# Optimization experiments

Hardware: AMD Instinct MI355X
Metric: run time of the kernel (lower is better)

## Reference

```python
import math
import jax, jax.numpy as jnp
from jax import lax

D_MODEL = 1024
BATCH = 4
SEQ = 4096
DEPTH = 2
DEC_BATCH = 8
DEC_SEQ = 4096

N_META = 16
N_MIXERS = 2
N_GDN_LAYERS = (DEPTH + 1) // 2
N_MLA_LAYERS = DEPTH // 2
NORM_EPS = 1e-6

GDN_HEADS = 8
GDN_DK = 128
GDN_DV = 256
GDN_CONV = 5
GDN_CHUNK = 64
GDN_QK_WIDTH = GDN_HEADS * GDN_DK
GDN_V_WIDTH = GDN_HEADS * GDN_DV
GDN_CONV_CH = 2 * GDN_QK_WIDTH + GDN_V_WIDTH
GDN_IN = GDN_CONV_CH + GDN_V_WIDTH + 4 * GDN_HEADS

MLA_HEADS = 16
MLA_Q_LORA = 512
MLA_KV_LORA = 256
MLA_NOPE = 128
MLA_ROPE = 64
MLA_DQK = MLA_NOPE + MLA_ROPE
MLA_DV = 128
MLA_V_WIDTH = MLA_HEADS * MLA_DV
MLA_IN = MLA_Q_LORA + MLA_KV_LORA + MLA_ROPE + MLA_V_WIDTH
ROPE_THETA = 10000.0
Q_BLOCK = 128


def _rmsnorm(x, g):
    xf = x.astype(jnp.float32)
    y = xf * lax.rsqrt(jnp.mean(xf * xf, axis=-1, keepdims=True) + NORM_EPS)
    return (y * g.astype(jnp.float32)).astype(x.dtype)


def _l2norm(x):
    xf = x.astype(jnp.float32)
    return xf * lax.rsqrt(jnp.sum(xf * xf, axis=-1, keepdims=True) + NORM_EPS)


def _gated_delta_chunked(q, k, v, beta, g):
    B, T, H, DK = q.shape
    DV = v.shape[-1]
    C = GDN_CHUNK
    N = T // C

    def blk(t):
        t = jnp.moveaxis(t, 2, 1)
        return t.reshape((B, H, N, C) + t.shape[3:])

    q, k, v, beta, g = blk(q), blk(k), blk(v), blk(beta), blk(g)
    gc = jnp.cumsum(g, axis=-1)
    gl = gc[..., -1]
    diff = gc[..., :, None] - gc[..., None, :]
    idx = jnp.arange(C)
    strict = idx[:, None] > idx[None, :]
    incl = idx[:, None] >= idx[None, :]
    decay_strict = jnp.exp(jnp.where(strict, diff, -jnp.inf))
    decay_incl = jnp.exp(jnp.where(incl, diff, -jnp.inf))
    kb = k * beta[..., None]
    a = jnp.einsum('bhnid,bhnjd->bhnij', kb, k) * decay_strict + jnp.eye(C, dtype=q.dtype)
    rhs = jnp.concatenate([v * beta[..., None], kb * jnp.exp(gc)[..., None]], axis=-1)
    sol = lax.linalg.triangular_solve(a, rhs, left_side=True, lower=True, unit_diagonal=True)
    u, w = sol[..., :DV], sol[..., DV:]
    attn = jnp.einsum('bhnid,bhnjd->bhnij', q, k) * decay_incl
    qg = q * jnp.exp(gc)[..., None]
    kd = k * jnp.exp(gl[..., None] - gc)[..., None]

    def step(S, inp):
        qg_c, w_c, u_c, kd_c, attn_c, gl_c = inp
        v_new = u_c - jnp.einsum('bhcd,bhde->bhce', w_c, S)
        o = jnp.einsum('bhcd,bhde->bhce', qg_c, S) + jnp.einsum('bhij,bhje->bhie', attn_c, v_new)
        S = S * jnp.exp(gl_c)[..., None, None] + jnp.einsum('bhcd,bhce->bhde', kd_c, v_new)
        return S, o

    xs = (jnp.moveaxis(qg, 2, 0), jnp.moveaxis(w, 2, 0), jnp.moveaxis(u, 2, 0),
          jnp.moveaxis(kd, 2, 0), jnp.moveaxis(attn, 2, 0), jnp.moveaxis(gl, 2, 0))
    S0 = jnp.zeros((B, H, DK, DV), q.dtype)
    _, o = lax.scan(step, S0, xs)
    o = jnp.moveaxis(o, 0, 2).reshape(B, H, T, DV)
    return jnp.moveaxis(o, 1, 2)


def _pad_seq(t, front, back):
    return jnp.pad(t, ((0, 0), (front, back)) + ((0, 0),) * (t.ndim - 2))


def _bidir_gated_delta(q, k, v, beta, g):
    L = q.shape[1]
    P = (-N_META) % GDN_CHUNK
    fwd = _gated_delta_chunked(_pad_seq(q, P, 0), _pad_seq(k, P, 0), _pad_seq(v, P, 0),
                               _pad_seq(beta[:, :, 0], P, 0), _pad_seq(g[:, :, 0], P, 0))[:, P:]
    qr, kr, vr = jnp.flip(q, 1), jnp.flip(k, 1), jnp.flip(v, 1)
    br, grv = jnp.flip(beta[:, :, 1], 1), jnp.flip(g[:, :, 1], 1)
    bwd = _gated_delta_chunked(_pad_seq(qr, 0, P), _pad_seq(kr, 0, P), _pad_seq(vr, 0, P),
                               _pad_seq(br, 0, P), _pad_seq(grv, 0, P))[:, :L]
    return fwd + jnp.flip(bwd, 1)


def _gdn_mixer(h, w_in, conv_w, a_log, dt_bias, o_norm_g, w_out):
    B, L, _ = h.shape
    proj = h @ w_in
    qkv = proj[..., :GDN_CONV_CH]
    z = proj[..., GDN_CONV_CH:GDN_CONV_CH + GDN_V_WIDTH]
    ba = proj[..., GDN_CONV_CH + GDN_V_WIDTH:].reshape(B, L, 2, 2, GDN_HEADS)
    half = GDN_CONV // 2
    qkv_p = jnp.pad(qkv, ((0, 0), (half, half), (0, 0)))
    conv = qkv_p[:, 0:L] * conv_w[0]
    for j in range(1, GDN_CONV):
        conv = conv + qkv_p[:, j:j + L] * conv_w[j]
    qkv = jax.nn.silu(conv)
    q = _l2norm(qkv[..., :GDN_QK_WIDTH].reshape(B, L, GDN_HEADS, GDN_DK)) * (GDN_DK ** -0.5)
    k = _l2norm(qkv[..., GDN_QK_WIDTH:2 * GDN_QK_WIDTH].reshape(B, L, GDN_HEADS, GDN_DK))
    v = qkv[..., 2 * GDN_QK_WIDTH:].reshape(B, L, GDN_HEADS, GDN_DV).astype(jnp.float32)
    beta = jax.nn.sigmoid(ba[:, :, 0].astype(jnp.float32))
    g = -jnp.exp(a_log.astype(jnp.float32)) * jax.nn.softplus(
        ba[:, :, 1].astype(jnp.float32) + dt_bias.astype(jnp.float32))
    o = _bidir_gated_delta(q, k, v, beta, g)
    o = _rmsnorm(o, o_norm_g).astype(h.dtype)
    y = o.reshape(B, L, GDN_V_WIDTH) * jax.nn.silu(z)
    return y @ w_out


def _rope(x, cos, sin):
    r = x.shape[-1] // 2
    x1, x2 = x[..., :r], x[..., r:]
    return jnp.concatenate([x1 * cos - x2 * sin, x2 * cos + x1 * sin], axis=-1).astype(x.dtype)


def _block_attention(q, k, v):
    B, L, H, Dq = q.shape
    nb = -(-L // Q_BLOCK)
    qp = _pad_seq(q, 0, nb * Q_BLOCK - L)
    qb = jnp.moveaxis(qp.reshape(B, nb, Q_BLOCK, H, Dq), 1, 0)
    scale = Dq ** -0.5

    def one(qblk):
        s = jnp.einsum('bqhd,bkhd->bhqk', qblk, k, preferred_element_type=jnp.float32) * scale
        p = jax.nn.softmax(s, axis=-1)
        return jnp.einsum('bhqk,bkhd->bqhd', p.astype(v.dtype), v)

    o = lax.map(one, qb)
    return jnp.moveaxis(o, 0, 1).reshape(B, nb * Q_BLOCK, H, v.shape[-1])[:, :L]


def _mla_mixer(h, w_in, q_norm_g, kv_norm_g, w_uq, w_ukv, qk_q_g, qk_k_g, w_out):
    B, L, _ = h.shape
    proj = h @ w_in
    o1 = MLA_Q_LORA
    o2 = o1 + MLA_KV_LORA
    o3 = o2 + MLA_ROPE
    cq = _rmsnorm(proj[..., :o1], q_norm_g)
    ckv = _rmsnorm(proj[..., o1:o2], kv_norm_g)
    k_pe = proj[..., o2:o3]
    z = proj[..., o3:]
    q = (cq @ w_uq).reshape(B, L, MLA_HEADS, MLA_DQK)
    kv = (ckv @ w_ukv).reshape(B, L, MLA_HEADS, MLA_NOPE + MLA_DV)
    k_nope, v = kv[..., :MLA_NOPE], kv[..., MLA_NOPE:]
    k = jnp.concatenate([k_nope, jnp.broadcast_to(k_pe[:, :, None, :], (B, L, MLA_HEADS, MLA_ROPE))], axis=-1)
    q = _rmsnorm(q, qk_q_g)
    k = _rmsnorm(k, qk_k_g)
    pos = jnp.arange(L, dtype=jnp.float32)
    inv = ROPE_THETA ** (-jnp.arange(0, MLA_ROPE, 2, dtype=jnp.float32) / MLA_ROPE)
    ang = pos[:, None] * inv[None, :]
    cos = jnp.cos(ang)[:, None, :]
    sin = jnp.sin(ang)[:, None, :]
    q = jnp.concatenate([q[..., :MLA_NOPE], _rope(q[..., MLA_NOPE:], cos, sin)], axis=-1)
    k = jnp.concatenate([k[..., :MLA_NOPE], _rope(k[..., MLA_NOPE:], cos, sin)], axis=-1)
    o = _block_attention(q, k, v)
    y = o.reshape(B, L, MLA_V_WIDTH) * jax.nn.silu(z)
    return y @ w_out


def _trunk(x, meta_tokens, ln_g, gdn_w_in, gdn_conv_w, gdn_a_log, gdn_dt_bias, gdn_o_norm_g, gdn_w_out,
           mla_w_in, mla_q_norm_g, mla_kv_norm_g, mla_w_uq, mla_w_ukv, mla_qk_q_g, mla_qk_k_g, mla_w_out):
    B = x.shape[0]
    meta = jnp.broadcast_to(meta_tokens[None].astype(x.dtype), (B, N_META, D_MODEL))
    h = jnp.concatenate([meta, x], axis=1)
    for i in range(DEPTH):
        hn = _rmsnorm(h, ln_g[i])
        j = i // N_MIXERS
        if i % N_MIXERS == 0:
            out = _gdn_mixer(hn, gdn_w_in[j], gdn_conv_w[j], gdn_a_log[j], gdn_dt_bias[j],
                             gdn_o_norm_g[j], gdn_w_out[j])
        else:
            out = _mla_mixer(hn, mla_w_in[j], mla_q_norm_g[j], mla_kv_norm_g[j], mla_w_uq[j],
                             mla_w_ukv[j], mla_qk_q_g[j], mla_qk_k_g[j], mla_w_out[j])
        h = h + out
    return h[:, N_META:]


def setup_inputs(seed: int = 0) -> dict:
    key = jax.random.key(seed)
    ks = jax.random.split(key, 20)
    f32 = jnp.float32

    def nrm(k, shape, scale):
        return jax.random.normal(k, shape, f32) * scale

    def gain(k, shape):
        return 1.0 + 0.02 * jax.random.normal(k, shape, f32)

    dt = jnp.exp(jax.random.uniform(ks[6], (N_GDN_LAYERS, 2, GDN_HEADS), f32,
                                    math.log(0.001), math.log(0.1)))
    dt_bias = dt + jnp.log(-jnp.expm1(-dt))
    a_log = jnp.log(jax.random.uniform(ks[5], (N_GDN_LAYERS, 2, GDN_HEADS), f32, 1.0, 16.0))
    return {
        'x_prompt': nrm(ks[0], (BATCH, SEQ, D_MODEL), 1.0),
        'x_sample': nrm(ks[1], (DEC_BATCH, DEC_SEQ, D_MODEL), 1.0),
        'meta_tokens': nrm(ks[2], (N_META, D_MODEL), 1.0),
        'ln_g': gain(ks[3], (DEPTH, D_MODEL)),
# ... rest of the reference not shown
```

## Files before the change

kernel.hip:

```cpp
#include <hip/hip_runtime.h>
#include <hip/hip_cooperative_groups.h>
#include <cstdio>
#include <cstdint>
namespace cg = cooperative_groups;

typedef unsigned short u16;
typedef __bf16 bf2_t __attribute__((ext_vector_type(2)));
typedef float f2_t __attribute__((ext_vector_type(2)));
using bf16x8 = __attribute__((ext_vector_type(8))) short;
using s16x4  = __attribute__((ext_vector_type(4))) short;
using f32x16 = __attribute__((ext_vector_type(16))) float;
using f32x4  = __attribute__((ext_vector_type(4))) float;
using u32x4  = __attribute__((ext_vector_type(4))) unsigned;
using u32x2  = __attribute__((ext_vector_type(2))) unsigned;
#define DI __device__ __forceinline__
#define SBAR() __builtin_amdgcn_sched_barrier(0)

DI unsigned pk2(float a, float b) { f2_t v = {a, b}; bf2_t r = __builtin_convertvector(v, bf2_t); return __builtin_bit_cast(unsigned, r); }
DI u16 f2bf(float a) { return (u16)(pk2(a, 0.f) & 0xffffu); }
DI float bf2f(u16 v) { return __uint_as_float(((unsigned)v) << 16); }
DI float bflo(unsigned v) { return __uint_as_float(v << 16); }
DI float bfhi(unsigned v) { return __uint_as_float(v & 0xffff0000u); }
DI int otid() { int t = __builtin_amdgcn_workitem_id_x(); asm volatile("" : "+v"(t)); return t; }
DI int crow(int r, int hi) { return (r & 3) + 8 * (r >> 2) + 4 * hi; }
DI float wave_sum(float v) {
#pragma unroll
  for (int m = 32; m >= 1; m >>= 1) v += __shfl_xor(v, m, 64);
  return v;
}
DI float silu(float x) { return x / (1.f + __expf(-x)); }

constexpr int D = 1024, TP = 4160, GS = 4, GR = GS * TP, NGRP = 3, PADR = 48, SEQ = 4096;
constexpr int GIN = 6176, GINP = 6400, MIN_ = 2880, MINP = 2944;
constexpr float EPS = 1e-6f;
constexpr int NCHUNK = 65;

constexpr size_t al256(size_t x) { return (x + 255) / 256 * 256; }
constexpr size_t OFF_WGIN  = 0;
constexpr size_t OFF_WGOUT = OFF_WGIN  + al256((size_t)GINP * 1024 * 2);
constexpr size_t OFF_WMIN  = OFF_WGOUT + al256((size_t)1024 * 2048 * 2);
constexpr size_t OFF_WUQ   = OFF_WMIN  + al256((size_t)MINP * 1024 * 2);
constexpr size_t OFF_WUKV  = OFF_WUQ   + al256((size_t)3072 * 512 * 2);
constexpr size_t OFF_WMOUT = OFF_WUKV  + al256((size_t)4096 * 256 * 2);
constexpr size_t OFF_ROPE  = OFF_WMOUT + al256((size_t)1024 * 2048 * 2);
constexpr size_t OFF_H1M   = OFF_ROPE  + al256((size_t)4112 * 64 * 4);
constexpr size_t OFF_HN    = OFF_H1M   + al256((size_t)12 * 16 * 1024 * 4);
constexpr size_t OFF_Z     = OFF_HN    + al256((size_t)GR * 1024 * 2);
constexpr size_t OFF_R     = OFF_Z     + al256((size_t)GR * 2048 * 2);
constexpr size_t OFF_P     = OFF_R;
constexpr size_t OFF_HALO  = OFF_P     + al256((size_t)GR * 4096 * 2);
constexpr size_t OFF_BA    = OFF_HALO  + al256((size_t)(GR / 64) * 4 * 4096 * 2);
constexpr size_t OFF_SC    = OFF_BA    + al256((size_t)GR * 32 * 4);
constexpr size_t OFF_TQ    = OFF_SC    + al256((size_t)GS * 8 * 2 * TP * 16);
constexpr size_t OFF_KT    = OFF_TQ    + al256((size_t)GS * 8 * 2 * NCHUNK * 16384);
constexpr size_t OFF_OF    = OFF_KT    + al256((size_t)GS * 8 * NCHUNK * 16384);
constexpr size_t OFF_OB    = OFF_OF    + al256((size_t)GR * 2048 * 2);
constexpr size_t END_GDN   = OFF_OB    + al256((size_t)GR * 2048 * 2);
constexpr size_t OFF_CQ    = OFF_R;
constexpr size_t OFF_CKV   = OFF_CQ    + al256((size_t)GR * 512 * 2);
constexpr size_t OFF_KPE   = OFF_CKV   + al256((size_t)GR * 256 * 2);
constexpr size_t OFF_ROWST = OFF_KPE   + al256((size_t)GR * 64 * 4);
constexpr size_t OFF_KPER  = OFF_ROWST + al256((size_t)GR * 4 * 4);
constexpr size_t OFF_QM    = OFF_KPER  + al256((size_t)GR * 64 * 4);
constexpr size_t OFF_KM    = OFF_QM    + al256((size_t)GR * 16 * 192 * 2);
constexpr size_t OFF_VM    = OFF_KM    + al256((size_t)GR * 16 * 192 * 2);
constexpr size_t OFF_Y     = OFF_VM    + al256((size_t)GR * 16 * 128 * 2);
constexpr size_t END_MLA   = OFF_Y     + al256((size_t)GR * 2048 * 2);
constexpr size_t WS_NEED   = END_MLA > END_GDN ? END_MLA : END_GDN;

constexpr int LDS_BYTES = 160 * 1024;

struct Params {
  const float *xp, *xs, *meta, *ln_g, *g_win, *g_conv, *g_alog, *g_dtb, *g_onorm, *g_wout;
  const float *m_win, *m_qn, *m_kvn, *m_wuq, *m_wukv, *m_qg, *m_kg, *m_wout;
  float* out; char* ws;
};

DI const float* h0_row(const Params& p, int sg, int pos) {
  return pos < 16 ? p.meta + (long)pos * D
                  : (sg < 4 ? p.xp + ((long)sg * SEQ + pos - 16) * D : p.xs + ((long)(sg - 4) * SEQ + pos - 16) * D);
}

DI void transpose_cvt(const float* __restrict__ src, u16* __restrict__ dst, int K, int N, int Npad,
                      const float* __restrict__ gain, int gmod, float* lds) {
  const int tid = otid();
  const int tK = K / 64, tN = Npad / 64;
  for (int tile = blockIdx.x; tile < tK * tN; tile += gridDim.x) {
    const int tk = tile % tK, tn = tile / tK;
#pragma unroll
    for (int i = 0; i < 2; ++i) {
      int kk = (tid >> 4) + 32 * i, nn = (tid & 15) * 4;
      int k = tk * 64 + kk, n = tn * 64 + nn;
      float4 v = make_float4(0.f, 0.f, 0.f, 0.f);
      if (n < N) v = *(const float4*)(src + (long)k * N + n);
      float gsc = gain ? gain[k % gmod] : 1.f;
      lds[kk * 65 + nn + 0] = v.x * gsc; lds[kk * 65 + nn + 1] = v.y * gsc;
      lds[kk * 65 + nn + 2] = v.z * gsc; lds[kk * 65 + nn + 3] = v.w * gsc;
    }
    __syncthreads();
    {
      int n = tid >> 3, k8 = (tid & 7) * 8;
      float f[8];
#pragma unroll
      for (int j = 0; j < 8; ++j) f[j] = lds[(k8 + j) * 65 + n];
      u32x4 w = {pk2(f[0], f[1]), pk2(f[2], f[3]), pk2(f[4], f[5]), pk2(f[6], f[7])};
      *(u32x4*)(dst + (long)(tn * 64 + n) * K + tk * 64 + k8) = w;
    }
    __syncthreads();
  }
}

DI void phase_prep(const Params& p, char* lds) {
  float* l = (float*)lds;
  transpose_cvt(p.g_win, (u16*)(p.ws + OFF_WGIN), 1024, GIN, GINP, p.ln_g, 1024, l);
  transpose_cvt(p.g_wout, (u16*)(p.ws + OFF_WGOUT), 2048, 1024, 1024, p.g_onorm, 256, l);
  transpose_cvt(p.m_win, (u16*)(p.ws + OFF_WMIN), 1024, MIN_, MINP, p.ln_g + 1024, 1024, l);
  transpose_cvt(p.m_wuq, (u16*)(p.ws + OFF_WUQ), 512, 3072, 3072, p.m_qn, 512, l);
  transpose_cvt(p.m_wukv, (u16*)(p.ws + OFF_WUKV), 256, 4096, 4096, p.m_kvn, 256, l);
  transpose_cvt(p.m_wout, (u16*)(p.ws + OFF_WMOUT), 2048, 1024, 1024, nullptr, 1, l);
  float* rope = (float*)(p.ws + OFF_ROPE);
  for (int i = blockIdx.x * 512 + otid(); i < 4112 * 32; i += gridDim.x * 512) {
    int pos = i >> 5, j = i & 31;
    float inv = __builtin_amdgcn_exp2f(-(float)j * (13.287712379549449f / 32.f));
    float ang = (float)pos * inv;
    float n = rintf(ang * 0.15915494309189535f);
    float rr = fmaf(-n, 6.28318548202514648f, ang); rr = fmaf(-n, -1.7484555e-7f, rr);
    float s = __sinf(rr), c = __cosf(rr);
    rope[pos * 64 + j] = c; rope[pos * 64 + 32 + j] = s;
  }
}

DI void phase_hn(const Params& p, int g, int layer) {
  const int lane = otid() & 63, wv = otid() >> 6;
  u16* HN = (u16*)(p.ws + OFF_HN);
  const float* h1m = (const float*)(p.ws + OFF_H1M);
  for (int row = blockIdx.x * 8 + wv; row < GR; row += gridDim.x * 8) {
    int seq = row / TP, r = row % TP, pos = r - PADR, sg = g * GS + seq;
    u16* dst = HN + (long)row * D;
    if (pos < 0) {
      u32x2 z = {0u, 0u};
#pragma unroll
      for (int i = 0; i < 4; ++i) *(u32x2*)(dst + i * 256 + lane * 4) = z;
      continue;
    }
    const float* src;
    if (layer == 0) src = h0_row(p, sg, pos);
    else src = pos < 16 ? h1m + ((long)sg * 16 + pos) * D : p.out + ((long)sg * SEQ + pos - 16) * D;
    float4 v[4]; float ss = 0.f;
#pragma unroll
    for (int i = 0; i < 4; ++i) { v[i] = *(const float4*)(src + i * 256 + lane * 4); ss += v[i].x * v[i].x + v[i].y * v[i].y + v[i].z * v[i].z + v[i].w * v[i].w; }
    ss = wave_sum(ss);
    float rs = rsqrtf(ss * (1.f / 1024.f) + EPS);
#pragma unroll
    for (int i = 0; i < 4; ++i) { u32x2 w = {pk2(v[i].x * rs, v[i].y * rs), pk2(v[i].z * rs, v[i].w * rs)}; *(u32x2*)(dst + i * 256 + lane * 4) = w; }
  }
}

template <int WM, int WN, int MT, int NT, class Epi>
DI void gemm_tile(const u16* __restrict__ A, int lda, const u16* __restrict__ Bt, int ldb, int K, int m0, int n0, char* lds, const Epi& epi) {
  constexpr int BM = WM * MT * 32, BN = WN * NT * 32, NA = BM * 8 / 512, NB = BN * 8 / 512;
  static_assert(WM * WN == 8, "8 waves");
  const int tid = otid(), lane = tid & 63, wid = tid >> 6, r32 = lane & 31, hi = lane >> 5;
  const int wm = wid / WN, wn = wid % WN;
  char* As = lds; char* Bs = lds + 2 * BM * 128;
  f32x16 acc[MT][NT];
#pragma unroll
  for (int a = 0; a < MT; ++a)
#pragma unroll
    for (int b = 0; b < NT; ++b)
#pragma unroll
      for (int r = 0; r < 16; ++r) acc[a][b][r] = 0.f;
  u32x4 ra[NA], rb[NB];
  const int nk = K / 64;
#define GLOAD(kt) do { _Pragma("unroll") for (int i = 0; i < NA; ++i) { int q = tid + 512 * i; int row = q >> 3, c = q & 7; \
      ra[i] = *(const u32x4*)(A + (long)(m0 + row) * lda + (kt) * 64 + c * 8); } \
    _Pragma("unroll") for (int i = 0; i < NB; ++i) { int q = tid + 512 * i; int row = q >> 3, c = q & 7; \
      rb[i] = *(const u32x4*)(Bt + (long)(n0 + row) * ldb + (kt) * 64 + c * 8); } } while (0)
#define SWRITE(buf) do { _Pragma("unroll") for (int i = 0; i < NA; ++i) { int q = tid + 512 * i; int row = q >> 3, c = q & 7; \
      *(u32x4*)(As + (buf) * BM * 128 + row * 128 + ((c ^ (row & 7)) << 4)) = ra[i]; } \
    _Pragma("unroll") for (int i = 0; i < NB; ++i) { int q = tid + 512 * i; int row = q >> 3, c = q & 7; \
      *(u32x4*)(Bs + (buf) * BN * 128 + row * 128 + ((c ^ (row & 7)) << 4)) = rb[i]; } } while (0)
  GLOAD(0); SWRITE(0); if (nk > 1) GLOAD(1);
  __syncthreads();
  for (int kt = 0; kt < nk; ++kt) {
    const int cur = kt & 1;
#pragma unroll
    for (int ks = 0; ks < 4; ++ks) {
      bf16x8 af[MT], bfr[NT];
      const int c = ks * 2 + hi;
#pragma unroll
      for (int a = 0; a < MT; ++a) { int row = (wm * MT + a) * 32 + r32; af[a] = *(const bf16x8*)(As + cur * BM * 128 + row * 128 + ((c ^ (row & 7)) << 4)); }
#pragma unroll
      for (int b = 0; b < NT; ++b) { int row = (wn * NT + b) * 32 + r32; bfr[b] = *(const bf16x8*)(Bs + cur * BN * 128 + row * 128 + ((c ^ (row & 7)) << 4)); }
#pragma unroll
      for (int a = 0; a < MT; ++a)
#pragma unroll
        for (int b = 0; b < NT; ++b) acc[a][b] = __builtin_amdgcn_mfma_f32_32x32x16_bf16(af[a], bfr[b], acc[a][b], 0, 0, 0);
    }
    if (kt + 1 < nk) { SWRITE(cur ^ 1); if (kt + 2 < nk) GLOAD(kt + 2); }
    __syncthreads();
  }
#undef GLOAD
#undef SWRITE
  epi(acc, m0 + wm * MT * 32, n0 + wn * NT * 32, lane);
}

struct EpiGin { u16 *P, *HALO, *Z; float* BA;
  DI void operator()(f32x16 (&acc)[2][2], int m0, int n0, int lane) const {
    const int r32 = lane & 31, hi = lane >> 5;
#pragma unroll
    for (int a = 0; a < 2; ++a)
#pragma unroll
      for (int b = 0; b < 2; ++b) {
        const int col = n0 + b * 32 + r32;
#pragma unroll
        for (int r = 0; r < 16; ++r) {
          const int row = m0 + a * 32 + crow(r, hi); const float v = acc[a][b][r];
          if (col < 4096) { u16 bv = f2bf(v); P[(long)row * 4096 + col] = bv; int rm = row & 63;
            if (rm < 2 || rm >= 62) HALO[((long)(row >> 6) * 4 + (rm < 2 ? rm : rm - 60)) * 4096 + col] = bv; }
          else if (col < 6144) Z[(long)row * 2048 + col - 4096] = f2bf(v);
          else if (col < GIN) BA[(long)row * 32 + col - 6144] = v;
        }
      }
  } };

struct EpiGout { Params p; int g; float* h1m;
  DI void operator()(f32x16 (&acc)[2][2], int m0, int n0, int lane) const {
    const int r32 = lane & 31, hi = lane >> 5;
#pragma unroll
    for (int a = 0; a < 2; ++a)
#pragma unroll
      for (int r = 0; r < 16; ++r) {
        const int row = m0 + a * 32 + crow(r, hi);
        const int seq = row / TP, rr = row % TP, pos = rr - PADR, sg = g * GS + seq;
        if (pos < 0) continue;
        const float* h0 = h0_row(p, sg, pos);
        float* dst = pos < 16 ? h1m + ((long)sg * 16 + pos) * D : p.out + ((long)sg * SEQ + pos - 16) * D;
#pragma unroll
        for (int b = 0; b < 2; ++b) { const int col = n0 + b * 32 + r32; dst[col] = h0[col] + acc[a][b][r]; }
      }
  } };

struct EpiMin { u16 *CQ, *CKV, *Z; float* KPE;
  DI void operator()(f32x16 (&acc)[2][2], int m0, int n0, int lane) const {
    const int r32 = lane & 31, hi = lane >> 5;
#pragma unroll
    for (int a = 0; a < 2; ++a)
#pragma unroll
      for (int b = 0; b < 2; ++b) {
        const int col = n0 + b * 32 + r32;
#pragma unroll
        for (int r = 0; r < 16; ++r) {
          const int row = m0 + a * 32 + crow(r, hi); const float v = acc[a][b][r];
          if (col < 512) CQ[(long)row * 512 + col] = f2bf(v);
          else if (col < 768) CKV[(long)row * 256 + col - 512] = f2bf(v);
          else if (col < 832) KPE[(long)row * 64 + col - 768] = v;
          else if (col < MIN_) Z[(long)row * 2048 + col - 832] = f2bf(v);
        }
      }
  } };

struct EpiQ { const float *rowst, *gq, *rope; u16* Q;
  DI void operator()(f32x16 (&acc)[1][6], int m0, int n0, int lane) const {
    const int r32 = lane & 31, hi = lane >> 5, head = n0 / 192;
    float ss[16];
#pragma unroll
    for (int r = 0; r < 16; ++r) {
      const int row = m0 + crow(r, hi); const float rq = rowst[row * 4 + 0]; float s = 0.f;
#pragma unroll
      for (int b = 0; b < 6; ++b) { acc[0][b][r] *= rq; s += acc[0][b][r] * acc[0][b][r]; }
      ss[r] = s;
    }
#pragma unroll
    for (int r = 0; r < 16; ++r) {
#pragma unroll
      for (int m = 16; m >= 1; m >>= 1) ss[r] += __shfl_xor(ss[r], m, 64);
    }
    float gc[6];
#pragma unroll
    for (int b = 0; b < 6; ++b) gc[b] = gq[b * 32 + r32];
#pragma unroll
    for (int r = 0; r < 16; ++r) {
      const int row = m0 + crow(r, hi); const int seq = row / TP, rr = row % TP; int pos = rr - PADR; pos = pos < 0 ? 0 : pos;
      const float rs = rsqrtf(ss[r] * (1.f / 192.f) + EPS);
      const float c = rope[pos * 64 + r32], s = rope[pos * 64 + 32 + r32];
      float x[6];
#pragma unroll
      for (int b = 0; b < 6; ++b) x[b] = acc[0][b][r] * rs * gc[b];
      const float x1 = x[4] * c - x[5] * s, x2 = x[5] * c + x[4] * s; x[4] = x1; x[5] = x2;
      u16* dst = Q + ((long)(seq * 16 + head) * TP + rr) * 192;
#pragma unroll
      for (int b = 0; b < 6; ++b) dst[b * 32 + r32] = f2bf(x[b]);
    }
  } };

struct EpiKV { const float *rowst, *gk, *kper; u16 *Kd, *Vd;
  DI void operator()(f32x16 (&acc)[1][4], int m0, int n0, int lane) const {
    const int r32 = lane & 31, hi = lane >> 5, head = n0 >> 8, isv = (n0 >> 7) & 1;
    if (isv) {
#pragma unroll
      for (int r = 0; r < 16; ++r) {
        const int row = m0 + crow(r, hi); const int seq = row / TP, rr = row % TP; const float rk = rowst[row * 4 + 1];
        u16* vd = Vd + ((long)(seq * 16 + head) * TP + rr) * 128;
#pragma unroll
        for (int b = 0; b < 4; ++b) vd[b * 32 + r32] = f2bf(acc[0][b][r] * rk);
      }
      return;
    }
    float ss[16];
#pragma unroll
    for (int r = 0; r < 16; ++r) {
      const int row = m0 + crow(r, hi); const float rk = rowst[row * 4 + 1]; float s = 0.f;
#pragma unroll
      for (int b = 0; b < 4; ++b) { acc[0][b][r] *= rk; s += acc[0][b][r] * acc[0][b][r]; }
      ss[r] = s;
    }
#pragma unroll
    for (int r = 0; r < 16; ++r) {
#pragma unroll
      for (int m = 16; m >= 1; m >>= 1) ss[r] += __shfl_xor(ss[r], m, 64);
    }
    float gc[4];
#pragma unroll
    for (int b = 0; b < 4; ++b) gc[b] = gk[b * 32 + r32];
#pragma unroll
    for (int r = 0; r < 16; ++r) {
      const int row = m0 + crow(r, hi); const int seq = row / TP, rr = row % TP;
      const float rs = rsqrtf((ss[r] + rowst[row * 4 + 2]) * (1.f / 192.f) + EPS);
      u16* kd = Kd + ((long)(seq * 16 + head) * TP + rr) * 192;
#pragma unroll
      for (int b = 0; b < 4; ++b) kd[b * 32 + r32] = f2bf(acc[0][b][r] * rs * gc[b]);
      kd[128 + r32] = f2bf(kper[(long)row * 64 + r32] * rs);
      kd[160 + r32] = f2bf(kper[(long)row * 64 + 32 + r32] * rs);
    }
  } };

struct EpiMout { float* out; int g;
  DI void operator()(f32x16 (&acc)[2][2], int m0, int n0, int lane) const {
    const int r32 = lane & 31, hi = lane >> 5;
#pragma unroll
    for (int a = 0; a < 2; ++a)
#pragma unroll
      for (int r = 0; r < 16; ++r) {
        const int row = m0 + a * 32 + crow(r, hi);
        const int seq = row / TP, rr = row % TP, pos = rr - PADR, sg = g * GS + seq;
        if (pos < 16) continue;
        float* dst = out + ((long)sg * SEQ + pos - 16) * D;
#pragma unroll
        for (int b = 0; b < 2; ++b) { const int col = n0 + b * 32 + r32; dst[col] += acc[a][b][r]; }
      }
  } };

template <int WM, int WN, int MT, int NT, class Epi>
DI void gemm_phase(const u16* A, int lda, const u16* Bt, int ldb, int K, int Npad, char* lds, const Epi& epi) {
  constexpr int BM = WM * MT * 32, BN = WN * NT * 32;
  const int nM = GR / BM, nN = Npad / BN;
  for (int t = blockIdx.x; t < nM * nN; t += gridDim.x) {
    const int tm = t % nM, tn = t / nM;
    gemm_tile<WM, WN, MT, NT, Epi>(A, lda, Bt, ldb, K, tm * BM, tn * BN, lds, epi);
  }
}

DI void phase_chunk(const Params& p, char* lds) {
  u16* P = (u16*)(p.ws + OFF_P); const u16* HALO = (const u16*)(p.ws + OFF_HALO);
  const float* BA = (const float*)(p.ws + OFF_BA); float* SCg = (float*)(p.ws + OFF_SC);
  u16* TQg = (u16*)(p.ws + OFF_TQ); u16* KTg = (u16*)(p.ws + OFF_KT);
  char* Qs = lds; char* Ks = lds + 16384; float* M0 = (float*)(lds + 32768);
  float* sbeta = (float*)(lds + 65536); float* sg = sbeta + 128; float* sgc = sg + 128;
  const int tid0 = otid();
  for (int item = blockIdx.x; item < GS * 8 * NCHUNK; item += gridDim.x) {
    int tid = tid0; asm volatile("" : "+v"(tid));
    const int lane = tid & 63, wid = tid >> 6, cp = tid & 255, rh = tid >> 8, part = (tid >> 6) & 3;
    const int ch = cp * 2;
    const int chunk = item % NCHUNK, h = (item / NCHUNK) % 8, seq = item / (NCHUNK * 8);
    const int col = ch < 128 ? h * 128 + ch : (ch < 256 ? 1024 + h * 128 + (ch - 128) : 2048 + h * 256 + (ch - 256));
    const int R0 = seq * TP + chunk * 64, cg_ = seq * NCHUNK + chunk;
    unsigned outv[32];
    {
      float w0[5], w1[5];
#pragma unroll
      for (int j = 0; j < 5; ++j) { w0[j] = p.g_conv[j * 4096 + col]; w1[j] = p.g_conv[j * 4096 + col + 1]; }
      unsigned x[36];
#pragma unroll
      for (int i = 0; i < 36; ++i) {
        const int rr = rh * 32 + i - 2;
        unsigned v = 0u;
        if (rr >= 0 && rr < 64) v = *(const unsigned*)(P + (long)(R0 + rr) * 4096 + col);
        else if (rr < 0) { if (cg_ > 0) v = *(const unsigned*)(HALO + ((long)(cg_ - 1) * 4 + 2 + (rr + 2)) * 4096 + col); }
        else { if (cg_ + 1 < GS * NCHUNK) v = *(const unsigned*)(HALO + ((long)(cg_ + 1) * 4 + (rr - 64)) * 4096 + col); }
        x[i] = v;
      }
#pragma unroll
      for (int o = 0; o < 32; ++o) {
        float a0 = 0.f, a1 = 0.f;
#pragma unroll
        for (int j = 0; j < 5; ++j) { a0 += w0[j] * bflo(x[o + j]); a1 += w1[j] * bfhi(x[o + j]); }
        a0 = silu(a0); a1 = silu(a1);
        if (part < 2) {
          float ss = wave_sum(a0 * a0 + a1 * a1);
          float sc = rsqrtf(ss + EPS) * (part == 0 ? 0.08838834764831845f : 1.f);
          a0 *= sc; a1 *= sc;
        }
        const int row = rh * 32 + o;
        if (chunk == 0 && row < PADR) { a0 = 0.f; a1 = 0.f; }
        outv[o] = pk2(a0, a1);
        if ((o & 3) == 3) SBAR();
      }
    }
    __syncthreads();
#pragma unroll
    for (int o = 0; o < 32; ++o) *(unsigned*)(P + (long)(R0 + rh * 32 + o) * 4096 + col) = outv[o];
    if (part < 2) {
      char* dstT = part == 0 ? Qs : Ks; const int chl = ch - part * 128;
#pragma unroll
      for (int o = 0; o < 32; ++o) { const int row = rh * 32 + o;
        *(unsigned*)(dstT + row * 256 + ((((chl >> 3) ^ (row & 7))) << 4) + (chl & 7) * 2) = outv[o]; }
      if (part == 1) {
        u16* kt = KTg + ((long)(seq * 8 + h) * NCHUNK + chunk) * 8192 + (long)chl * 64 + rh * 32;
#pragma unroll
        for (int q4 = 0; q4 < 4; ++q4) {
          u32x4 lo, hi4;
#pragma unroll
          for (int e = 0; e < 4; ++e) { const unsigned a = outv[q4 * 8 + 2 * e], b = outv[q4 * 8 + 2 * e + 1];
            lo[e] = (a & 0xffffu) | (b << 16); hi4[e] = (a >> 16) | (b & 0xffff0000u); }
          *(u32x4*)(kt + q4 * 8) = lo; *(u32x4*)(kt + 64 + q4 * 8) = hi4;
          SBAR();
        }
      }
    }
    if (tid < 128) {
      const int r = tid & 63, dir = tid >> 6; const long row = R0 + r;
      const float b = BA[row * 32 + dir * 8 + h], a = BA[row * 32 + 16 + dir * 8 + h];
      float beta = 1.f / (1.f + __expf(-b));
      float xx = a + p.g_dtb[dir * 8 + h];
      float sp = xx > 20.f ? xx : __logf(1.f + __expf(xx));
      float gg = -__expf(p.g_alog[dir * 8 + h]) * sp;
      if (chunk == 0 && r < PADR) { beta = 0.f; gg = 0.f; }
      float gc = gg;
#pragma unroll
      for (int off = 1; off < 64; off <<= 1) {
        const float up = __shfl_up(gc, off, 64), dn = __shfl_down(gc, off, 64);
        if (dir == 0) { if (r >= off) gc += up; } else { if (r + off < 64) gc += dn; }
      }
      const float gl = __shfl(gc, dir == 0 ? 63 : 0, 64);
      sbeta[dir * 64 + r] = beta; sgc[dir * 64 + r] = gc;
      f32x4 st = {beta, __expf(gc), __expf(gl - gc), __expf(gl)};
      *(f32x4*)(SCg + ((long)((seq * 8 + h) * 2 + dir) * TP + chunk * 64 + r) * 4) = st;
    }
    __syncthreads();
    {
      const int kind = wid >> 2, qi = (wid >> 1) & 1, qj = wid & 1;
      int r32 = lane & 31, hi = lane >> 5;
      asm volatile("" : "+v"(r32), "+v"(hi));
      const char* At = kind ? Qs : Ks;
      f32x16 acc;
#pragma unroll
      for (int r = 0; r < 16; ++r) acc[r] = 0.f;
#pragma unroll
      for (int ks = 0; ks < 8; ++ks) {
        const int c = ks * 2 + hi; const int ra = qi * 32 + r32, rb = qj * 32 + r32;
        bf16x8 af = *(const bf16x8*)(At + ra * 256 + ((c ^ (ra & 7)) << 4));
        bf16x8 bfr = *(const bf16x8*)(Ks + rb * 256 + ((c ^ (rb & 7)) << 4));
        acc = __builtin_amdgcn_mfma_f32_32x32x16_bf16(af, bfr, acc, 0, 0, 0);
        if (ks & 1) SBAR();
      }
      const int j = qj * 32 + r32;
      u16* Ag0 = TQg + ((long)((seq * 8 + h) * 2 + 0) * NCHUNK + chunk) * 8192 + 4096;
      u16* Ag1 = TQg + ((long)((seq * 8 + h) * 2 + 1) * NCHUNK + chunk) * 8192 + 4096;
      const float gj0 = sgc[j], gj1 = sgc[64 + j];
#pragma unroll
      for (int r = 0; r < 16; ++r) {
        const int i = qi * 32 + crow(r, hi);
        const float e0 = __expf(fminf(sgc[i] - gj0, 0.f)), e1 = __expf(fminf(sgc[64 + i] - gj1, 0.f));
        if (kind == 0) {
          M0[i * 64 + j] = j < i ? sbeta[i] * acc[r] * e0 : 0.f;
          M0[4096 + (63 - i) * 64 + (63 - j)] = j > i ? sbeta[64 + i] * acc[r] * e1 : 0.f;
        } else {
          Ag0[i * 64 + j] = f2bf(j <= i ? acc[r] * e0 : 0.f);
          Ag1[i * 64 + j] = f2bf(j >= i ? acc[r] * e1 : 0.f);
        }
        SBAR();
      }
    }
    __syncthreads();
    if (wid < 2) {
      const int d = wid; const float* M = M0 + d * 4096; float* Tl = M0 + 8192 + d * 4096;
#pragma unroll 4
      for (int a = 0; a < 64; ++a) Tl[a * 64 + lane] = 0.f;
#pragma unroll 1
      for (int a = 0; a < 64; ++a) {
        float acc = (a == lane) ? 1.f : 0.f;
        const int nb4 = (a + 3) >> 2;
#pragma unroll 2
        for (int b4 = 0; b4 < nb4; ++b4) {
          const f32x4 m = *(const f32x4*)(M + a * 64 + b4 * 4);
          acc -= m[0] * Tl[(b4 * 4 + 0) * 64 + lane]; acc -= m[1] * Tl[(b4 * 4 + 1) * 64 + lane];
          acc -= m[2] * Tl[(b4 * 4 + 2) * 64 + lane]; acc -= m[3] * Tl[(b4 * 4 + 3) * 64 + lane];
        }
        Tl[a * 64 + lane] = acc;
      }
      u16* Tg = TQg + ((long)((seq * 8 + h) * 2 + d) * NCHUNK + chunk) * 8192;
#pragma unroll 4
      for (int a = 0; a < 64; ++a) {
        const float tv = Tl[a * 64 + lane];
        if (d == 0) Tg[a * 64 + lane] = f2bf(tv); else Tg[(63 - a) * 64 + (63 - lane)] = f2bf(tv);
      }
    }
  }
}

DI bf16x8 pack8(f32x4 a, f32x4 b) { u32x4 w = {pk2(a[0], a[1]), pk2(a[2], a[3]), pk2(b[0], b[1]), pk2(b[2], b[3])}; return __builtin_bit_cast(bf16x8, w); }
DI bf16x8 ld_frag(const char* ptr) { u32x2 lo = *(const u32x2*)ptr; u32x2 hi = *(const u32x2*)(ptr + 32); u32x4 w = {lo[0], lo[1], hi[0], hi[1]}; return __builtin_bit_cast(bf16x8, w); }
#define MFMA16(a, b, c) __builtin_amdgcn_mfma_f32_16x16x32_bf16((a), (b), (c), 0, 0, 0)
constexpr int SB_Q = 0, SB_K = 17408, SB_KT = 34816, SB_T = 53248, SB_A = 62464, SB_V = 71680, SB_SC = 79872, SB_SIZE = 80896;

DI void scan_load(const Params& p, int seq, int h, int dir, int dvq, int cc, char* B, int lt) {
  const u16* P = (const u16*)(p.ws + OFF_P);
  const long R0 = (long)seq * TP + cc * 64;
  const u16* Pq = P + R0 * 4096 + h * 128; const u16* Pk = Pq + 1024; const u16* Pv = P + R0 * 4096 + 2048 + h * 256 + dvq * 64;
  const u16* KTg = (const u16*)(p.ws + OFF_KT) + ((long)(seq * 8 + h) * NCHUNK + cc) * 8192;
  const u16* Tg = (const u16*)(p.ws + OFF_TQ) + ((long)((seq * 8 + h) * 2 + dir) * NCHUNK + cc) * 8192;
// ... 145 lines not shown
DI int v_st(int k, int c) { const int kk = (k & ~0xC) | ((k & 4) << 1) | ((k & 8) >> 1); return ((kk >> 3) * 4 + (c >> 5)) * 512 + ((kk & 7) * 32 + (c & 31)) * 2; }
DI int v_rd_base(int lane) { return ((lane & 3) << 3) | (((lane >> 2) & 3) << 6) | (((lane >> 4) & 1) << 5) | (((lane >> 5) & 1) << 8); }
constexpr int v_rd_off(int d0, int ks, int half) { return d0 * 512 + ks * 4096 + half * 2048; }
template <int OFF> DI s16x4 tr_read(int vb) {
  s16x4 r; asm volatile("ds_read_b64_tr_b16 %0, %1 offset:%2" : "=&v"(r) : "v"(vb), "i"(OFF) : "memory"); return r;
}
template <int D0> DI void pv_one(f32x16& od, int vb, bf16x8 pa0, bf16x8 pa1, bf16x8 pa2, bf16x8 pa3) {
  const s16x4 l0 = tr_read<v_rd_off(D0, 0, 0)>(vb), h0 = tr_read<v_rd_off(D0, 0, 1)>(vb), l1 = tr_read<v_rd_off(D0, 1, 0)>(vb), h1 = tr_read<v_rd_off(D0, 1, 1)>(vb);
  const s16x4 l2 = tr_read<v_rd_off(D0, 2, 0)>(vb), h2 = tr_read<v_rd_off(D0, 2, 1)>(vb), l3 = tr_read<v_rd_off(D0, 3, 0)>(vb), h3 = tr_read<v_rd_off(D0, 3, 1)>(vb);
  asm volatile("s_waitcnt lgkmcnt(0)" ::: "memory"); SBAR();
#define PKV(L, H) (bf16x8){L[0], L[1], L[2], L[3], H[0], H[1], H[2], H[3]}
  od = __builtin_amdgcn_mfma_f32_32x32x16_bf16(pa0, PKV(l0, h0), od, 0, 0, 0);
  od = __builtin_amdgcn_mfma_f32_32x32x16_bf16(pa1, PKV(l1, h1), od, 0, 0, 0);
  od = __builtin_amdgcn_mfma_f32_32x32x16_bf16(pa2, PKV(l2, h2), od, 0, 0, 0);
  od = __builtin_amdgcn_mfma_f32_32x32x16_bf16(pa3, PKV(l3, h3), od, 0, 0, 0);
#undef PKV
}

DI void attn_item(const u16* __restrict__ Qb, const u16* __restrict__ Kh, const u16* __restrict__ Vh, int q0,
                  u16* __restrict__ Yb, const u16* __restrict__ Zb, char* lds) {
  const int tid = otid(), wid = tid >> 6, lane = tid & 63, r32 = lane & 31, hi = lane >> 5;
  char* V_lds = lds; char* K_lds = lds + 2 * SHM_V;
  float* wsf = (float*)(lds + 2 * SHM_V + 2 * SHM_K) + wid * 64; float* li_l = wsf; float* al_l = wsf + 32;
  constexpr float C = ATT_SCALE * 1.4426950408889634f;
  float m_reg = -1e30f, l_reg = 0.f;
  f32x16 o[4];
#pragma unroll
  for (int d = 0; d < 4; ++d)
#pragma unroll
    for (int r = 0; r < 16; ++r) o[d][r] = 0.f;
  bf16x8 qr[12];
  const int qrow = q0 + wid * 32 + r32;
#pragma unroll
  for (int d0 = 0; d0 < 12; ++d0) {
    bf16x8 z = {0, 0, 0, 0, 0, 0, 0, 0};
    qr[d0] = qrow < TP ? *(const bf16x8*)(Qb + (long)qrow * 192 + d0 * 16 + hi * 8) : z;
  }
  const int sr = tid >> 4, sc = (tid & 15) * 8, vst0 = v_st(sr, sc), vst1 = v_st(32 + sr, sc);
  const int vb0 = (int)(uintptr_t)V_lds + v_rd_base(lane);
  u32x4 kst[3], vst[2];
#define KLOAD(k0) do { _Pragma("unroll") for (int i = 0; i < 3; ++i) { int q = tid + 512 * i; int row = q / 24, c = q % 24; \
      kst[i] = *(const u32x4*)(Kh + (long)((k0) + row) * 192 + c * 8); } } while (0)
#define VLOAD(k0) do { vst[0] = *(const u32x4*)(Vh + (long)((k0) + sr) * 128 + sc); vst[1] = *(const u32x4*)(Vh + (long)((k0) + 32 + sr) * 128 + sc); } while (0)
#define KWRITE(b) do { _Pragma("unroll") for (int i = 0; i < 3; ++i) { int q = tid + 512 * i; int row = q / 24, c = q % 24; \
      *(u32x4*)(K_lds + (b) * SHM_K + row * 384 + ((c * 16) ^ ((row & 7) << 4))) = kst[i]; } } while (0)
#define VWRITE(b) do { *(u32x4*)(V_lds + (b) * SHM_V + vst0) = vst[0]; *(u32x4*)(V_lds + (b) * SHM_V + vst1) = vst[1]; } while (0)
  constexpr int NT = TP / 64;
  __syncthreads();
  KLOAD(0); VLOAD(0); KWRITE(0); VWRITE(0); VLOAD(64);
  __syncthreads();
#pragma unroll 1
  for (int j = 0; j < NT; ++j) {
    const int cur = j & 1;
    f32x16 p0, p1;
#pragma unroll
    for (int r = 0; r < 16; ++r) { p0[r] = 0.f; p1[r] = 0.f; }
    const char* Kc = K_lds + cur * SHM_K;
#pragma unroll
    for (int d0 = 0; d0 < 12; ++d0) {
      const int cb = (d0 * 16 + hi * 8) * 2;
      bf16x8 b0 = *(const bf16x8*)(Kc + r32 * 384 + (cb ^ ((r32 & 7) << 4)));
      bf16x8 b1 = *(const bf16x8*)(Kc + (32 + r32) * 384 + (cb ^ ((r32 & 7) << 4)));
      p0 = __builtin_amdgcn_mfma_f32_32x32x16_bf16(b0, qr[d0], p0, 0, 0, 0);
      p1 = __builtin_amdgcn_mfma_f32_32x32x16_bf16(b1, qr[d0], p1, 0, 0, 0);
      if ((d0 & 1) == 1) SBAR();
    }
    if (j + 1 < NT) { VWRITE(cur ^ 1); KLOAD((j + 1) * 64); }
    if (j == 0) {
#pragma unroll
      for (int r = 0; r < 16; ++r) p0[r] = -1e30f;
#pragma unroll
      for (int r = 0; r < 8; ++r) p1[r] = -1e30f;
    }
    float pmax = p0[0];
#pragma unroll
    for (int r = 1; r < 16; ++r) pmax = fmaxf(pmax, p0[r]);
#pragma unroll
    for (int r = 0; r < 16; ++r) pmax = fmaxf(pmax, p1[r]);
    { auto rr = __builtin_amdgcn_permlane32_swap(__float_as_uint(pmax), __float_as_uint(pmax), false, false);
      pmax = fmaxf(__uint_as_float(rr[0]), __uint_as_float(rr[1])); }
    float mn, alpha;
    if (__all(pmax - m_reg <= ATT_THR / ATT_SCALE)) { mn = m_reg; alpha = 1.f; }
    else { mn = fmaxf(m_reg, pmax); alpha = __builtin_amdgcn_exp2f((m_reg - mn) * C); m_reg = mn; }
    if (__any(alpha < 1.f)) {
      if (hi == 0) al_l[r32] = alpha;
      asm volatile("s_waitcnt lgkmcnt(0)" ::: "memory");
#pragma unroll
      for (int r = 0; r < 16; ++r) { const float a = al_l[crow(r, hi)];
#pragma unroll
        for (int d = 0; d < 4; ++d) o[d][r] *= a; }
    }
    const float mnC = -mn * C;
    float ps = 0.f;
#pragma unroll
    for (int r = 0; r < 16; ++r) { p0[r] = __builtin_amdgcn_exp2f(fmaf(p0[r], C, mnC)); p1[r] = __builtin_amdgcn_exp2f(fmaf(p1[r], C, mnC)); ps += p0[r] + p1[r]; }
    { auto rr = __builtin_amdgcn_permlane32_swap(__float_as_uint(ps), __float_as_uint(ps), false, false);
      ps = __uint_as_float(rr[0]) + __uint_as_float(rr[1]); }
    l_reg = l_reg * alpha + ps;
    bf16x8 pa0, pa1, pa2, pa3;
#define PK4(PP, BASE, OUT) do { unsigned a0 = pk2(PP[BASE + 0], PP[BASE + 1]), a1 = pk2(PP[BASE + 2], PP[BASE + 3]); \
    unsigned b0 = pk2(PP[BASE + 4], PP[BASE + 5]), b1 = pk2(PP[BASE + 6], PP[BASE + 7]); \
    auto r0 = __builtin_amdgcn_permlane32_swap(a0, b0, false, false); auto r1 = __builtin_amdgcn_permlane32_swap(a1, b1, false, false); \
    u32x4 w = {r0[0], r1[0], r0[1], r1[1]}; OUT = __builtin_bit_cast(bf16x8, w); } while (0)
    PK4(p0, 0, pa0); PK4(p0, 8, pa1); PK4(p1, 0, pa2); PK4(p1, 8, pa3);
#undef PK4
    const int vb = vb0 + cur * SHM_V;
    pv_one<0>(o[0], vb, pa0, pa1, pa2, pa3); pv_one<1>(o[1], vb, pa0, pa1, pa2, pa3);
    pv_one<2>(o[2], vb, pa0, pa1, pa2, pa3); pv_one<3>(o[3], vb, pa0, pa1, pa2, pa3);
    if (j + 1 < NT) { KWRITE(cur ^ 1); if (j + 2 < NT) VLOAD((j + 2) * 64); }
    __syncthreads();
  }
#undef KLOAD
#undef VLOAD
#undef KWRITE
#undef VWRITE
  if (hi == 0) li_l[r32] = l_reg;
  asm volatile("s_waitcnt lgkmcnt(0)" ::: "memory");
#pragma unroll
  for (int r = 0; r < 16; ++r) {
    const int orow = q0 + wid * 32 + crow(r, hi);
    const float rl = 1.f / li_l[crow(r, hi)];
    if (orow < TP) {
#pragma unroll
      for (int d0 = 0; d0 < 4; ++d0) {
        const long off = (long)orow * 2048 + d0 * 32 + r32;
        Yb[off] = f2bf(o[d0][r] * rl * silu(bf2f(Zb[off])));
      }
    }
  }
}

DI void phase_attn(const Params& p, char* lds) {
  const u16* QM = (const u16*)(p.ws + OFF_QM); const u16* KM = (const u16*)(p.ws + OFF_KM); const u16* VM = (const u16*)(p.ws + OFF_VM);
  u16* Y = (u16*)(p.ws + OFF_Y); const u16* Z = (const u16*)(p.ws + OFF_Z);
  const int b = blockIdx.x, x = b & 7, lb = b >> 3;
  if (gridDim.x == 256) {
    for (int it = 0; it < 5; ++it) {
      int pair, qb;
      if (it < 4) { pair = x + 8 * (2 * it + (lb >> 4)); qb = lb & 15; }
      else { if (b >= 64) break; pair = b; qb = 16; }
      const int seq = pair >> 4, head = pair & 15;
      attn_item(QM + (long)pair * TP * 192, KM + (long)pair * TP * 192, VM + (long)pair * TP * 128, qb * 256,
                Y + (long)seq * TP * 2048 + head * 128, Z + (long)seq * TP * 2048 + head * 128, lds);
    }
  } else {
    for (int item = b; item < 64 * 17; item += gridDim.x) {
      const int pair = item / 17, qb = item % 17; const int seq = pair >> 4, head = pair & 15;
      attn_item(QM + (long)pair * TP * 192, KM + (long)pair * TP * 192, VM + (long)pair * TP * 128, qb * 256,
                Y + (long)seq * TP * 2048 + head * 128, Z + (long)seq * TP * 2048 + head * 128, lds);
    }
  }
}

__global__ void __launch_bounds__(512) fwd_mega(Params p) {
  extern __shared__ __attribute__((aligned(16))) char lds[];
  cg::grid_group grid = cg::this_grid();
  char* ws = p.ws;
  phase_prep(p, lds);
  for (int g = 0; g < NGRP; ++g) {
    phase_hn(p, g, 0);
    grid.sync();
    { EpiGin e{(u16*)(ws + OFF_P), (u16*)(ws + OFF_HALO), (u16*)(ws + OFF_Z), (float*)(ws + OFF_BA)};
      gemm_phase<4, 2, 2, 2>((const u16*)(ws + OFF_HN), 1024, (const u16*)(ws + OFF_WGIN), 1024, 1024, GINP, lds, e); }
    grid.sync();
    phase_chunk(p, lds);
    grid.sync();
    phase_scan(p, lds);
    grid.sync();
    phase_gate(p);
    grid.sync();
    { EpiGout e{p, g, (float*)(ws + OFF_H1M)};
      gemm_phase<4, 2, 2, 2>((const u16*)(ws + OFF_OF), 2048, (const u16*)(ws + OFF_WGOUT), 2048, 2048, 1024, lds, e); }
    grid.sync();
    phase_hn(p, g, 1);
    grid.sync();
    { EpiMin e{(u16*)(ws + OFF_CQ), (u16*)(ws + OFF_CKV), (u16*)(ws + OFF_Z), (float*)(ws + OFF_KPE)};
      gemm_phase<4, 2, 2, 2>((const u16*)(ws + OFF_HN), 1024, (const u16*)(ws + OFF_WMIN), 1024, 1024, MINP, lds, e); }
    grid.sync();
    phase_rowstats(p);
    grid.sync();
    { EpiQ e{(const float*)(ws + OFF_ROWST), p.m_qg, (const float*)(ws + OFF_ROPE), (u16*)(ws + OFF_QM)};
      gemm_phase<8, 1, 1, 6>((const u16*)(ws + OFF_CQ), 512, (const u16*)(ws + OFF_WUQ), 512, 512, 3072, lds, e); }
    { EpiKV e{(const float*)(ws + OFF_ROWST), p.m_kg, (const float*)(ws + OFF_KPER), (u16*)(ws + OFF_KM), (u16*)(ws + OFF_VM)};
      gemm_phase<8, 1, 1, 4>((const u16*)(ws + OFF_CKV), 256, (const u16*)(ws + OFF_WUKV), 256, 256, 4096, lds, e); }
    grid.sync();
    phase_attn(p, lds);
    grid.sync();
    { EpiMout e{p.out, g};
      gemm_phase<4, 2, 2, 2>((const u16*)(ws + OFF_Y), 2048, (const u16*)(ws + OFF_WMOUT), 2048, 2048, 1024, lds, e); }
    grid.sync();
  }
}

extern "C" void kernel_launch(void* const* d_in, const int* in_sizes, int n_in,
                              void* d_out, int out_size, void* d_ws, size_t ws_size,
                              hipStream_t stream) {
  static int grid_blocks = 0;
  if (!grid_blocks) {
    int dev = 0, cus = 0, per_cu = 0;
    (void)hipGetDevice(&dev);
    (void)hipDeviceGetAttribute(&cus, hipDeviceAttributeMultiprocessorCount, dev);
    (void)hipFuncSetAttribute((const void*)fwd_mega, hipFuncAttributeMaxDynamicSharedMemorySize, LDS_BYTES);
    (void)hipOccupancyMaxActiveBlocksPerMultiprocessor(&per_cu, fwd_mega, 512, LDS_BYTES);
    if (per_cu < 1) { fprintf(stderr, "occupancy query returned %d\n", per_cu); per_cu = 1; }
    if (per_cu > 1) per_cu = 1;
    grid_blocks = cus * per_cu;
  }
  if (ws_size < WS_NEED) { fprintf(stderr, "workspace too small: %zu < %zu\n", ws_size, (size_t)WS_NEED); return; }
  Params p{};
  p.xp = (const float*)d_in[0]; p.xs = (const float*)d_in[1]; p.meta = (const float*)d_in[2]; p.ln_g = (const float*)d_in[3];
  p.g_win = (const float*)d_in[4]; p.g_conv = (const float*)d_in[5]; p.g_alog = (const float*)d_in[6]; p.g_dtb = (const float*)d_in[7];
  p.g_onorm = (const float*)d_in[8]; p.g_wout = (const float*)d_in[9]; p.m_win = (const float*)d_in[10]; p.m_qn = (const float*)d_in[11];
  p.m_kvn = (const float*)d_in[12]; p.m_wuq = (const float*)d_in[13]; p.m_wukv = (const float*)d_in[14]; p.m_qg = (const float*)d_in[15];
  p.m_kg = (const float*)d_in[16]; p.m_wout = (const float*)d_in[17]; p.out = (float*)d_out; p.ws = (char*)d_ws;
  void* args[] = {&p};
  hipError_t e = hipLaunchCooperativeKernel((void*)fwd_mega, dim3(grid_blocks), dim3(512), args, LDS_BYTES, stream);
  if (e != hipSuccess) fprintf(stderr, "cooperative launch failed: %s (grid %d)\n", hipGetErrorString(e), grid_blocks);
}
```

Before: 9.977 ms.

## Replace cooperative grid.sync with hierarchical per-XCD atomic barrier

Swaps the cooperative-groups grid barrier between phases for a custom two-level barrier. Blocks first arrive on a per-XCD counter, then one leader per XCD arrives on a top-level counter, with generation counters, sleeps and a timeout escape. The goal is to cut the cost of the many grid-wide barriers per layer by reducing cross-XCD atomic contention. It also moves the chunk phase's LDS scratch offsets and adds REP_* repetition macros (default 1) for timing experiments. The spin timeout risks silently breaking synchronization if it fires.

```diff
diff --git a/kernel.hip b/kernel.hip
--- a/kernel.hip
+++ b/kernel.hip
@@ -66,9 +66,19 @@
 constexpr size_t OFF_VM    = OFF_KM    + al256((size_t)GR * 16 * 192 * 2);
 constexpr size_t OFF_Y     = OFF_VM    + al256((size_t)GR * 16 * 128 * 2);
 constexpr size_t END_MLA   = OFF_Y     + al256((size_t)GR * 2048 * 2);
-constexpr size_t WS_NEED   = END_MLA > END_GDN ? END_MLA : END_GDN;
+constexpr size_t OFF_BAR   = END_MLA > END_GDN ? END_MLA : END_GDN;
+constexpr size_t WS_NEED   = OFF_BAR + 16384;
 
 constexpr int LDS_BYTES = 160 * 1024;
+#ifndef REP_ATTN
+#define REP_ATTN 1
+#endif
+#ifndef REP_SCAN
+#define REP_SCAN 1
+#endif
+#ifndef REP_GEMM
+#define REP_GEMM 1
+#endif
 
 struct Params {
   const float *xp, *xs, *meta, *ln_g, *g_win, *g_conv, *g_alog, *g_dtb, *g_onorm, *g_wout;
@@ -366,7 +376,7 @@
   const float* BA = (const float*)(p.ws + OFF_BA); float* SCg = (float*)(p.ws + OFF_SC);
   u16* TQg = (u16*)(p.ws + OFF_TQ); u16* KTg = (u16*)(p.ws + OFF_KT);
   char* Qs = lds; char* Ks = lds + 16384; float* M0 = (float*)(lds + 32768);
-  float* sbeta = (float*)(lds + 65536); float* sg = sbeta + 128; float* sgc = sg + 128;
+  float* sbeta = (float*)(lds + 98304); float* sg = sbeta + 128; float* sgc = sg + 128;
   const int tid0 = otid();
   for (int item = blockIdx.x; item < GS * 8 * NCHUNK; item += gridDim.x) {
     int tid = tid0; asm volatile("" : "+v"(tid));
@@ -818,43 +828,112 @@
   }
 }
 
+
+#define XB_TMO      128
+#define XB_XCNT(j)  (256  + 64 * (j))
+#define XB_XSUB(j)  (1280 + 64 * (j))
+#define XB_XGEN(j)  (2304 + 64 * (j))
+#define XB_TOP      3328
+#define XB_TOPGEN   3392
+#define XCD_BAR_WORDS 3456
+#define XB_SPIN_CAP (1u << 18)
+#define LAS __attribute__((address_space(3)))
+DI unsigned xb_ld(unsigned* p)              { return __hip_atomic_load(p, __ATOMIC_RELAXED, __HIP_MEMORY_SCOPE_AGENT); }
+DI unsigned xb_add(unsigned* p, unsigned v) { return __hip_atomic_fetch_add(p, v, __ATOMIC_RELAXED, __HIP_MEMORY_SCOPE_AGENT); }
+DI unsigned xb_xcc_id() { return (unsigned)__builtin_amdgcn_s_getreg((3 << 11) | 20) & 0xFu; }
+#define XB_SPIN(cond, bar) do { unsigned _sp = 0; while (cond) { __builtin_amdgcn_s_sleep(1); \
+    if ((++_sp & 255u) == 0u) { if (xb_ld(&(bar)[XB_TMO])) break; if (_sp > XB_SPIN_CAP) { atomicAdd(&(bar)[XB_TMO], 1u); break; } } } } while (0)
+struct XcdBarrier { unsigned* bar; unsigned x; volatile LAS unsigned* st; };
+DI XcdBarrier xcd_barrier_post(unsigned* bar, volatile LAS unsigned* st) {
+  XcdBarrier b; b.bar = bar; b.x = xb_xcc_id(); b.st = st;
+  if (__builtin_amdgcn_workitem_id_x() == 0) (void)xb_add(&bar[XB_XCNT(b.x)], 1u);
+  return b;
+}
+DI void xcd_barrier_complete(unsigned* bar, unsigned x, unsigned& nloc, unsigned& nx) {
+  const unsigned G = gridDim.x * gridDim.y * gridDim.z;
+  unsigned sum, cnt, mine, sp = 0u;
+  for (;;) {
+    sum = 0u; cnt = 0u; mine = 0u;
+#pragma unroll
+    for (unsigned j = 0; j < 16; ++j) { const unsigned c = xb_ld(&bar[XB_XCNT(j)]); sum += c; cnt += (c > 0u) ? 1u : 0u; mine = (j == x) ? c : mine; }
+    if (sum == G) break;
+    __builtin_amdgcn_s_sleep(1);
+    if ((++sp & 255u) == 0u) { if (xb_ld(&bar[XB_TMO])) break; if (sp > XB_SPIN_CAP) { atomicAdd(&bar[XB_TMO], 1u); break; } }
+  }
+  nloc = mine > 0u ? mine : 1u; nx = cnt > 0u ? cnt : 1u;
+}
+DI void xcd_barrier(const XcdBarrier& b) {
+  asm volatile("s_waitcnt vmcnt(0)" ::: "memory");
+  __syncthreads();
+  if (__builtin_amdgcn_workitem_id_x() == 0) {
+    unsigned* bar = b.bar;
+    __builtin_amdgcn_s_waitcnt(0);
+    unsigned nloc = b.st[0], nx = b.st[1];
+    if (nloc == 0u) { xcd_barrier_complete(bar, b.x, nloc, nx); b.st[0] = nloc; b.st[1] = nx; }
+    const unsigned old = xb_add(&bar[XB_XSUB(b.x)], 1u);
+    const unsigned gen = old / nloc;
+    if (old + 1u == (gen + 1u) * nloc) {
+      __builtin_amdgcn_fence(__ATOMIC_RELEASE, "agent");
+      asm volatile("s_waitcnt vmcnt(0)" ::: "memory");
+      const unsigned og = xb_add(&bar[XB_TOP], 1u);
+      const unsigned tg = og / nx;
+      if (og + 1u == (tg + 1u) * nx) xb_add(&bar[XB_TOPGEN], 1u);
+      else XB_SPIN(xb_ld(&bar[XB_TOPGEN]) == tg, bar);
+      __builtin_amdgcn_fence(__ATOMIC_ACQUIRE, "agent");
+      xb_add(&bar[XB_XGEN(b.x)], 1u);
+      asm volatile("s_waitcnt vmcnt(0)" ::: "memory");
+    } else {
+      XB_SPIN(xb_ld(&bar[XB_XGEN(b.x)]) == gen, bar);
+      __builtin_amdgcn_fence(__ATOMIC_ACQUIRE, "agent");
+      asm volatile("s_waitcnt vmcnt(0)" ::: "memory");
+    }
+  }
+  __syncthreads();
+}
+
 __global__ void __launch_bounds__(512) fwd_mega(Params p) {
   extern __shared__ __attribute__((aligned(16))) char lds[];
   cg::grid_group grid = cg::this_grid();
   char* ws = p.ws;
+  unsigned* barw = (unsigned*)(ws + OFF_BAR);
+  if (blockIdx.x == 0) for (int i = otid(); i < XCD_BAR_WORDS; i += 512) barw[i] = 0u;
+  volatile LAS unsigned* xst = (volatile LAS unsigned*)(lds + LDS_BYTES - 16);
+  if (otid() == 0) { xst[0] = 0u; xst[1] = 0u; }
+  grid.sync();
+  const XcdBarrier xb = xcd_barrier_post(barw, xst);
   phase_prep(p, lds);
   for (int g = 0; g < NGRP; ++g) {
     phase_hn(p, g, 0);
-    grid.sync();
+    xcd_barrier(xb);
     { EpiGin e{(u16*)(ws + OFF_P), (u16*)(ws + OFF_HALO), (u16*)(ws + OFF_Z), (float*)(ws + OFF_BA)};
-      gemm_phase<4, 2, 2, 2>((const u16*)(ws + OFF_HN), 1024, (const u16*)(ws + OFF_WGIN), 1024, 1024, GINP, lds, e); }
-    grid.sync();
+      for (int rep = 0; rep < REP_GEMM; ++rep) gemm_phase<4, 2, 2, 2>((const u16*)(ws + OFF_HN), 1024, (const u16*)(ws + OFF_WGIN), 1024, 1024, GINP, lds, e); }
+    xcd_barrier(xb);
     phase_chunk(p, lds);
-    grid.sync();
-    phase_scan(p, lds);
-    grid.sync();
+    xcd_barrier(xb);
+    for (int rep = 0; rep < REP_SCAN; ++rep) phase_scan(p, lds);
+    xcd_barrier(xb);
     phase_gate(p);
-    grid.sync();
+    xcd_barrier(xb);
     { EpiGout e{p, g, (float*)(ws + OFF_H1M)};
-      gemm_phase<4, 2, 2, 2>((const u16*)(ws + OFF_OF), 2048, (const u16*)(ws + OFF_WGOUT), 2048, 2048, 1024, lds, e); }
-    grid.sync();
+      for (int rep = 0; rep < REP_GEMM; ++rep) gemm_phase<4, 2, 2, 2>((const u16*)(ws + OFF_OF), 2048, (const u16*)(ws + OFF_WGOUT), 2048, 2048, 1024, lds, e); }
+    xcd_barrier(xb);
     phase_hn(p, g, 1);
-    grid.sync();
+    xcd_barrier(xb);
     { EpiMin e{(u16*)(ws + OFF_CQ), (u16*)(ws + OFF_CKV), (u16*)(ws + OFF_Z), (float*)(ws + OFF_KPE)};
-      gemm_phase<4, 2, 2, 2>((const u16*)(ws + OFF_HN), 1024, (const u16*)(ws + OFF_WMIN), 1024, 1024, MINP, lds, e); }
-    grid.sync();
+      for (int rep = 0; rep < REP_GEMM; ++rep) gemm_phase<4, 2, 2, 2>((const u16*)(ws + OFF_HN), 1024, (const u16*)(ws + OFF_WMIN), 1024, 1024, MINP, lds, e); }
+    xcd_barrier(xb);
     phase_rowstats(p);
-    grid.sync();
+    xcd_barrier(xb);
     { EpiQ e{(const float*)(ws + OFF_ROWST), p.m_qg, (const float*)(ws + OFF_ROPE), (u16*)(ws + OFF_QM)};
-      gemm_phase<8, 1, 1, 6>((const u16*)(ws + OFF_CQ), 512, (const u16*)(ws + OFF_WUQ), 512, 512, 3072, lds, e); }
+      for (int rep = 0; rep < REP_GEMM; ++rep) gemm_phase<8, 1, 1, 6>((const u16*)(ws + OFF_CQ), 512, (const u16*)(ws + OFF_WUQ), 512, 512, 3072, lds, e); }
     { EpiKV e{(const float*)(ws + OFF_ROWST), p.m_kg, (const float*)(ws + OFF_KPER), (u16*)(ws + OFF_KM), (u16*)(ws + OFF_VM)};
-      gemm_phase<8, 1, 1, 4>((const u16*)(ws + OFF_CKV), 256, (const u16*)(ws + OFF_WUKV), 256, 256, 4096, lds, e); }
-    grid.sync();
-    phase_attn(p, lds);
-    grid.sync();
+      for (int rep = 0; rep < REP_GEMM; ++rep) gemm_phase<8, 1, 1, 4>((const u16*)(ws + OFF_CKV), 256, (const u16*)(ws + OFF_WUKV), 256, 256, 4096, lds, e); }
+    xcd_barrier(xb);
+    for (int rep = 0; rep < REP_ATTN; ++rep) phase_attn(p, lds);
+    xcd_barrier(xb);
     { EpiMout e{p.out, g};
       gemm_phase<4, 2, 2, 2>((const u16*)(ws + OFF_Y), 2048, (const u16*)(ws + OFF_WMOUT), 2048, 2048, 1024, lds, e); }
-    grid.sync();
+    xcd_barrier(xb);
   }
 }
 
```

After: 9.225 ms. -7.5%, faster.
